# Optimization experiments

Measured on AMD Instinct MI355X. Metric: run time of the kernel, lower is better.

## Reference

```python
"""Hybrid interleaved decoder trunk: 4 post-norm (DeepNorm) layers.

Layer i uses token mixer (i mod 3): 0 = differential attention, 1 = dilated
sliding-window attention (LongNet-style mixture of dilations), 2 = gated linear
attention (GLA, chunked). Every mixer is causal. Every layer is followed by a
dense squared-ReLU MLP. Positional scheme: ALiBi on all softmax heads.
Residual update: x <- LayerNorm(alpha * x + sublayer(x)).

Inputs : x (BATCH, SEQ, D_MODEL) float32 plus per-layer parameters.
Output : (BATCH, SEQ, D_MODEL) float32.
"""
import math
import jax, jax.numpy as jnp
from jax import lax

D_MODEL = 1024
BATCH = 8
SEQ = 4096
DEPTH = 4

N_MIXERS = 3
DA_HEADS = 8
DA_HEAD_DIM = 64
Q_BLOCK = 128
DIL_GROUPS = ((128, 1), (512, 4), (2048, 16))
DIL_HEADS = 8
DIL_HEAD_DIM = 128
DIL_BLOCK = 128
GLA_HEADS = 4
GLA_DK = D_MODEL // 2
GLA_DV = D_MODEL
GLA_GATE_RANK = 16
GLA_TAU = 16.0
GLA_CHUNK = 64
D_FF = 4 * D_MODEL
ALPHA = (2 * DEPTH) ** 0.25
BETA = (8 * DEPTH) ** -0.25
LN_EPS = 1e-5
RMS_EPS = 1e-6


def layer_norm(x, g, b):
    xf = x.astype(jnp.float32)
    mu = jnp.mean(xf, axis=-1, keepdims=True)
    var = jnp.mean(jnp.square(xf - mu), axis=-1, keepdims=True)
    return ((xf - mu) * lax.rsqrt(var + LN_EPS) * g + b).astype(x.dtype)


def rms_norm(x, g):
    xf = x.astype(jnp.float32)
    return (xf * lax.rsqrt(jnp.mean(xf * xf, axis=-1, keepdims=True) + RMS_EPS) * g).astype(x.dtype)


def alibi_slopes(n_heads):
    return 2.0 ** (-8.0 * jnp.arange(1, n_heads + 1, dtype=jnp.float32) / n_heads)


def diff_lambda_init(layer_idx):
    return 0.8 - 0.6 * math.exp(-0.3 * layer_idx)


def diff_attention(x, w_in, lam_q1, lam_k1, lam_q2, lam_k2, subln_g, w_out, lambda_init):
    B, S, _ = x.shape
    H, d = DA_HEADS, DA_HEAD_DIM
    q, k, v = jnp.split(x @ w_in, 3, axis=-1)
    q = q.reshape(B, S, H, 2, d).transpose(0, 2, 3, 1, 4)
    k = k.reshape(B, S, H, 2, d).transpose(0, 2, 3, 1, 4)
    v = v.reshape(B, S, H, 2 * d).transpose(0, 2, 1, 3)
    lam = (jnp.exp(jnp.sum(lam_q1.astype(jnp.float32) * lam_k1.astype(jnp.float32)))
           - jnp.exp(jnp.sum(lam_q2.astype(jnp.float32) * lam_k2.astype(jnp.float32)))
           + lambda_init)
    slopes = alibi_slopes(H)
    scale = d ** -0.5
    outs = []
    for blk in range(S // Q_BLOCK):
        q0 = blk * Q_BLOCK
        kv_len = q0 + Q_BLOCK
        s = jnp.einsum('bhmqd,bhmkd->bhmqk', q[:, :, :, q0:kv_len],
                       k[:, :, :, :kv_len]).astype(jnp.float32) * scale
        dist = (q0 + jnp.arange(Q_BLOCK))[:, None] - jnp.arange(kv_len)[None, :]
        bias = -slopes[:, None, None] * dist.astype(jnp.float32)
        s = jnp.where(dist >= 0, s + bias[None, :, None], -jnp.inf)
        p = jax.nn.softmax(s, axis=-1)
        a = p[:, :, 0] - lam * p[:, :, 1]
        outs.append(jnp.einsum('bhqk,bhkd->bhqd', a.astype(v.dtype), v[:, :, :kv_len]))
    o = jnp.concatenate(outs, axis=2)
    o = rms_norm(o, subln_g) * (1.0 - lambda_init)
    return o.transpose(0, 2, 1, 3).reshape(B, S, H * 2 * d) @ w_out


def strided_window_attention(q, k, v, window, dil, slopes):
    """q,k,v [B,S,H,dh]. Query t attends to t, t-dil, ..., t-window (causal).
    Keys are gathered by stride: position s = l*dil + r goes to phase r, index l,
    so the dilated window becomes a contiguous band of window/dil keys.
    Returns output [B,S,H,dh] and log softmax denominator [B,S,H]."""
    B, S, H, dh = q.shape
    L = S // dil
    W = window // dil
    BLK = DIL_BLOCK
    nb = -(-L // BLK)
    Lp = nb * BLK

    def to_phase(t):
        t = t.reshape(B, L, dil, H, dh).transpose(0, 2, 3, 1, 4)
        return jnp.pad(t, ((0, 0), (0, 0), (0, 0), (0, Lp - L), (0, 0)))

    def with_prev(t):
        t = jnp.pad(t, ((0, 0), (0, 0), (0, 0), (BLK, 0), (0, 0)))
        prev = t[:, :, :, :Lp].reshape(B, dil, H, nb, BLK, dh)
        cur = t[:, :, :, BLK:].reshape(B, dil, H, nb, BLK, dh)
        return jnp.concatenate([prev, cur], axis=4)

    qb = to_phase(q).reshape(B, dil, H, nb, BLK, dh)
    kb = with_prev(to_phase(k))
    vb = with_prev(to_phase(v))
    s = jnp.einsum('brhnqd,brhnkd->brhnqk', qb, kb).astype(jnp.float32) * (dh ** -0.5)
    qi = jnp.arange(BLK)
    kj = jnp.arange(2 * BLK)
    dist = qi[:, None] + BLK - kj[None, :]
    kpos = jnp.arange(nb)[:, None] * BLK + kj[None, :] - BLK
    valid = ((dist >= 0) & (dist <= W))[None] & (kpos >= 0)[:, None, :]
    bias = -slopes[:, None, None] * (dist * dil).astype(jnp.float32)
    s = jnp.where(valid, s + bias[:, None], -jnp.inf)
    lse = jax.nn.logsumexp(s, axis=-1)
    p = jnp.exp(s - lse[..., None])
    o = jnp.einsum('brhnqk,brhnkd->brhnqd', p.astype(vb.dtype), vb)
    o = o.reshape(B, dil, H, Lp, dh)[:, :, :, :L].transpose(0, 3, 1, 2, 4).reshape(B, S, H, dh)
    lse = lse.reshape(B, dil, H, Lp)[..., :L].transpose(0, 3, 1, 2).reshape(B, S, H)
    return o, lse


def dilated_attention(x, w_in, w_out):
    B, S, _ = x.shape
    H, dh = DIL_HEADS, DIL_HEAD_DIM
    G = len(DIL_GROUPS)
    qkv = (x @ w_in).reshape(B, S, G, 3, H, dh)
    slopes = alibi_slopes(H)
    outs, lses = [], []
    for g, (window, dil) in enumerate(DIL_GROUPS):
        o, lse = strided_window_attention(qkv[:, :, g, 0], qkv[:, :, g, 1], qkv[:, :, g, 2],
                                          window, dil, slopes)
        outs.append(o)
        lses.append(lse)
    wts = jax.nn.softmax(jnp.stack(lses, axis=0), axis=0)
    o = jnp.sum(wts[..., None].astype(x.dtype) * jnp.stack(outs, axis=0), axis=0)
    return o.reshape(B, S, H * dh) @ w_out


def gla_attention(x, w_in, w_gate2, b_gate, gnorm_g, w_out):
    B, S, _ = x.shape
    H, C = GLA_HEADS, GLA_CHUNK
    dk, dv = GLA_DK // H, GLA_DV // H
    nc = S // C
    proj = x @ w_in
    q, k, v, r, g_low = jnp.split(
        proj, [GLA_DK, 2 * GLA_DK, 2 * GLA_DK + GLA_DV, 2 * GLA_DK + 2 * GLA_DV], axis=-1)
    log_a = jax.nn.log_sigmoid((g_low @ w_gate2 + b_gate).astype(jnp.float32)) / GLA_TAU

    def chunked(t, d):
        return t.astype(jnp.float32).reshape(B, nc, C, H, d).transpose(1, 0, 3, 2, 4)

    qc = chunked(q, dk) * (dk ** -0.5)
    kc = chunked(k, dk)
    vc = chunked(v, dv)
    bcum = jnp.cumsum(chunked(log_a, dk), axis=3)
    b_last = bcum[:, :, :, -1:]
    q_dec = qc * jnp.exp(bcum)
    k_intra = kc * jnp.exp(-bcum)
    k_state = kc * jnp.exp(b_last - bcum)
    causal = jnp.tril(jnp.ones((C, C), dtype=bool))
    s = jnp.where(causal, jnp.einsum('nbhqd,nbhkd->nbhqk', q_dec, k_intra), 0.0)
    o_intra = jnp.einsum('nbhqk,nbhkd->nbhqd', s, vc)

    def step(state, inp):
        q_c, k_c, v_c, decay = inp
        o = jnp.einsum('bhqd,bhde->bhqe', q_c, state)
        state = state * decay[:, :, 0, :, None] + jnp.einsum('bhkd,bhke->bhde', k_c, v_c)
        return state, o

    state0 = jnp.zeros((B, H, dk, dv), jnp.float32)
    _, o_inter = lax.scan(step, state0, (q_dec, k_state, vc, jnp.exp(b_last)))
    o = rms_norm(o_intra + o_inter, gnorm_g)
    o = o.transpose(1, 0, 3, 2, 4).reshape(B, S, H * dv).astype(x.dtype)
    o = o * jax.nn.silu(r)
    return o @ w_out


def squared_relu_mlp(x, w1, w2):
    return jnp.square(jax.nn.relu(x @ w1)) @ w2


def setup_inputs(seed: int = 0) -> dict:
    key = jax.random.key(seed)
    keys = iter(jax.random.split(key, 96))

    def dense(fan_in, fan_out, scale=1.0):
        return jax.random.normal(next(keys), (fan_in, fan_out), jnp.float32) * (scale * fan_in ** -0.5)

    def gain(n):
        return 1.0 + 0.02 * jax.random.normal(next(keys), (n,), jnp.float32)

    def small(n, scale=0.02):
        return scale * jax.random.normal(next(keys), (n,), jnp.float32)

    inputs = {"x": jax.random.normal(next(keys), (BATCH, SEQ, D_MODEL), jnp.float32)}
    for i in range(DEPTH):
        p = f"l{i}_"
        kind = i % N_MIXERS
        if kind == 0:
            inputs[p + "w_in"] = dense(D_MODEL, 3 * DA_HEADS * 2 * DA_HEAD_DIM)
            inputs[p + "lam_q1"] = small(DA_HEAD_DIM, 0.1)
            inputs[p + "lam_k1"] = small(DA_HEAD_DIM, 0.1)
            inputs[p + "lam_q2"] = small(DA_HEAD_DIM, 0.1)
            inputs[p + "lam_k2"] = small(DA_HEAD_DIM, 0.1)
            inputs[p + "subln_g"] = gain(2 * DA_HEAD_DIM)
            inputs[p + "w_out"] = dense(DA_HEADS * 2 * DA_HEAD_DIM, D_MODEL, BETA)
        elif kind == 1:
            inputs[p + "w_in"] = dense(D_MODEL, len(DIL_GROUPS) * 3 * DIL_HEADS * DIL_HEAD_DIM)
            inputs[p + "w_out"] = dense(DIL_HEADS * DIL_HEAD_DIM, D_MODEL, BETA)
        else:
            inputs[p + "w_in"] = dense(D_MODEL, 2 * GLA_DK + 2 * GLA_DV + GLA_GATE_RANK)
            inputs[p + "w_gate2"] = dense(GLA_GATE_RANK, GLA_DK)
            inputs[p + "b_gate"] = small(GLA_DK, 0.5)
            inputs[p + "gnorm_g"] = gain(GLA_DV // GLA_HEADS)
            inputs[p + "w_out"] = dense(GLA_DV, D_MODEL, BETA)
        inputs[p + "ln1_g"] = gain(D_MODEL)
        inputs[p + "ln1_b"] = small(D_MODEL)
        inputs[p + "w_ff1"] = dense(D_MODEL, D_FF)
        inputs[p + "w_ff2"] = dense(D_FF, D_MODEL, BETA)
        inputs[p + "ln2_g"] = gain(D_MODEL)
        inputs[p + "ln2_b"] = small(D_MODEL)
    return inputs


def reference(x,
              l0_w_in, l0_lam_q1, l0_lam_k1, l0_lam_q2, l0_lam_k2, l0_subln_g, l0_w_out,
              l0_ln1_g, l0_ln1_b, l0_w_ff1, l0_w_ff2, l0_ln2_g, l0_ln2_b,
              l1_w_in, l1_w_out,
              l1_ln1_g, l1_ln1_b, l1_w_ff1, l1_w_ff2, l1_ln2_g, l1_ln2_b,
              l2_w_in, l2_w_gate2, l2_b_gate, l2_gnorm_g, l2_w_out,
              l2_ln1_g, l2_ln1_b, l2_w_ff1, l2_w_ff2, l2_ln2_g, l2_ln2_b,
              l3_w_in, l3_lam_q1, l3_lam_k1, l3_lam_q2, l3_lam_k2, l3_subln_g, l3_w_out,
              l3_ln1_g, l3_ln1_b, l3_w_ff1, l3_w_ff2, l3_ln2_g, l3_ln2_b):
    layer_params = (
        ((l0_w_in, l0_lam_q1, l0_lam_k1, l0_lam_q2, l0_lam_k2, l0_subln_g, l0_w_out),
         (l0_ln1_g, l0_ln1_b, l0_w_ff1, l0_w_ff2, l0_ln2_g, l0_ln2_b)),
        ((l1_w_in, l1_w_out),
         (l1_ln1_g, l1_ln1_b, l1_w_ff1, l1_w_ff2, l1_ln2_g, l1_ln2_b)),
        ((l2_w_in, l2_w_gate2, l2_b_gate, l2_gnorm_g, l2_w_out),
         (l2_ln1_g, l2_ln1_b, l2_w_ff1, l2_w_ff2, l2_ln2_g, l2_ln2_b)),
        ((l3_w_in, l3_lam_q1, l3_lam_k1, l3_lam_q2, l3_lam_k2, l3_subln_g, l3_w_out),
         (l3_ln1_g, l3_ln1_b, l3_w_ff1, l3_w_ff2, l3_ln2_g, l3_ln2_b)),
    )
    for i in range(DEPTH):
        mix_p, (g1, b1, w1, w2, g2, b2) = layer_params[i]
        kind = i % N_MIXERS
        if kind == 0:
            y = diff_attention(x, *mix_p, lambda_init=diff_lambda_init(i))
        elif kind == 1:
            y = dilated_attention(x, *mix_p)
        else:
            y = gla_attention(x, *mix_p)
        x = layer_norm(ALPHA * x + y, g1, b1)
        x = layer_norm(ALPHA * x + squared_relu_mlp(x, w1, w2), g2, b2)
    return x
```

## Files before the change

### kernel.hip

```cpp
#include <hip/hip_runtime.h>
#include <hip/hip_cooperative_groups.h>
#include <cstdio>
namespace cg = cooperative_groups;

#ifndef MULTI_LAUNCH
#define MULTI_LAUNCH 0
#endif

#define REP_MIXG 1
#define REP_FFN1 1
#define REP_DIL0 1
#define REP_GATE 1
#define REP_SCAN 1
#define REP_DIFF 1
#define REP_PREP 1
#define DI __device__ __forceinline__
#define LAS __attribute__((address_space(3)))
typedef unsigned short bf16_t;
typedef short bf16x8 __attribute__((ext_vector_type(8)));
typedef short s16x4 __attribute__((ext_vector_type(4)));
typedef float f32x2 __attribute__((ext_vector_type(2)));
typedef float f32x4 __attribute__((ext_vector_type(4)));
typedef float f32x16 __attribute__((ext_vector_type(16)));
typedef unsigned u32x2 __attribute__((ext_vector_type(2)));
typedef unsigned u32x4 __attribute__((ext_vector_type(4)));
typedef __bf16 bf2_t __attribute__((ext_vector_type(2)));

constexpr int M_TOK = 32768, DM = 1024, SEQ = 4096, NPH = 35;
constexpr float LOG2E = 1.4426950408889634f;
constexpr float ALPHA_RES = 1.681792830507429f;
constexpr size_t MiB = 1024 * 1024;
constexpr size_t XB_OFF = 0, WB_OFF = 64 * MiB, SCR_OFF = 104 * MiB, BAR_OFF = 491 * MiB, WS_NEED = 492 * MiB;
constexpr int LDS_PHASE_BYTES = 131072, LDS_BYTES = LDS_PHASE_BYTES + 256;

struct Params {
    const float* in[46];
    float* out;
    unsigned char* ws;
    int ph_lo, ph_hi;
};

DI unsigned pk2(float lo, float hi) { f32x2 f = {lo, hi}; bf2_t v = __builtin_convertvector(f, bf2_t); return __builtin_bit_cast(unsigned, v); }
DI bf16_t f2bf(float x) { return (bf16_t)(pk2(x, 0.f) & 0xffffu); }
DI float bf2f(bf16_t v) { return __uint_as_float(((unsigned)v) << 16); }
DI float wave_sum(float v) {
#pragma unroll
    for (int o = 1; o < 64; o <<= 1) v += __shfl_xor(v, o);
    return v;
}
DI int mk_tid(int wv) { int w = wv; asm volatile("" : "+s"(w)); int l = __builtin_amdgcn_mbcnt_hi(~0u, __builtin_amdgcn_mbcnt_lo(~0u, 0u)); asm volatile("" : "+v"(l)); return w * 64 + l; }
DI unsigned char* opq(unsigned char* p) { asm volatile("" : "+s"(p)); return p; }
DI int opaque_bid() { int b = blockIdx.x; asm volatile("" : "+s"(b)); return b; }
DI float fexp2(float x) { return __builtin_amdgcn_exp2f(x); }
DI int crow(int i, int hh) { return (i & 3) + 8 * (i >> 2) + 4 * hh; }
#define MFMA32(a, b, c) __builtin_amdgcn_mfma_f32_32x32x16_bf16((a), (b), (c), 0, 0, 0)
DI bf16x8 cat44(s16x4 lo, s16x4 hi) { return __builtin_shufflevector(lo, hi, 0, 1, 2, 3, 4, 5, 6, 7); }
DI bf16x8 pack8(const f32x16& x, int s) {
    u32x4 w;
    w.x = pk2(x[8 * s + 0], x[8 * s + 1]); w.y = pk2(x[8 * s + 2], x[8 * s + 3]);
    w.z = pk2(x[8 * s + 4], x[8 * s + 5]); w.w = pk2(x[8 * s + 6], x[8 * s + 7]);
    return __builtin_bit_cast(bf16x8, w);
}
DI f32x16 zero16() { f32x16 z; for (int i = 0; i < 16; ++i) z[i] = 0.f; return z; }

constexpr int BM = 256, BK = 64, HALF = 128, HTB = HALF * BK * 2, NXCD = 8, WGM = 8;
DI int lds_byte(int r, int c) { const int st = (r >> 4) * 2 + (c >> 5), rr = r & 15, cc = c & 31, ob = rr * 64 + cc * 2; return st * 1024 + (ob ^ (((ob >> 9) & 1) << 5)); }
DI void stage_rc(int b, int& R, int& C) { const int st = b / 1024, sb = b % 1024, swz = sb ^ (((sb >> 9) & 1) << 5); R = (st >> 1) * 16 + swz / 64; C = (st & 1) * 32 + (swz % 64) / 2; }
DI int perm32(int rho) { const int n = rho >> 4, i = rho & 15; return 8 * (i >> 2) + 4 * n + (i & 3); }

struct Unit { int pm, pn; };
struct GemmD { const bf16_t* A; const bf16_t* Bt; int lda, ldb, K, nM, nN, dil, L; };
struct StaticOrder {
    int nM, nN, nwg, G, c;
    DI void init(int nM_, int nN_, int G_, int c_) { nM = nM_; nN = nN_; nwg = nM * nN; G = G_; c = c_; }
    DI bool next(int i, Unit& u) const {
        const long Lx = (long)i * G + c; if (Lx >= nwg) return false;
        int wgid = (int)Lx; { const int q = nwg / NXCD, r = nwg % NXCD, xcd = wgid % NXCD, off = wgid / NXCD; wgid = (xcd < r ? xcd * (q + 1) : r * (q + 1) + (xcd - r) * q) + off; }
        const int nig = WGM * nN, gid = wgid / nig, fm = gid * WGM, gsz = (nM - fm) < WGM ? (nM - fm) : WGM;
        u.pm = fm + ((wgid % nig) % gsz); u.pn = (wgid % nig) / gsz; return true;
    }
};

template <int ACT  > struct EpiBf16 {
    static constexpr bool PERM = true;
    bf16_t* O; size_t ldc;
    DI void operator()(const f32x4 (&acc)[2][2][4][2], const Unit& u, int wr, int wc, int fr, int fq) const {
        const int row0 = u.pm * BM + wr * 64 + fr; const int col0 = u.pn * BM + wc * 32 + 8 * fq;
#pragma unroll
        for (int ai = 0; ai < 2; ++ai)
#pragma unroll
            for (int m = 0; m < 4; ++m) { bf16_t* rowp = O + (size_t)(row0 + ai * HALF + m * 16) * ldc + col0;
#pragma unroll
                for (int bj = 0; bj < 2; ++bj) { f32x4 v0 = acc[ai][bj][m][0], v1 = acc[ai][bj][m][1];
                    if (ACT == 1) {
#pragma unroll
                        for (int j = 0; j < 4; ++j) { float a = fmaxf(v0[j], 0.f), b = fmaxf(v1[j], 0.f); v0[j] = a * a; v1[j] = b * b; } }
                    u32x4 w; w.x = pk2(v0[0], v0[1]); w.y = pk2(v0[2], v0[3]); w.z = pk2(v1[0], v1[1]); w.w = pk2(v1[2], v1[3]);
                    *(u32x4*)(rowp + bj * HALF) = w; } }
    }
};
struct EpiRes {
    static constexpr bool PERM = true;
    const bf16_t* res; bf16_t* out;
    DI void operator()(const f32x4 (&acc)[2][2][4][2], const Unit& u, int wr, int wc, int fr, int fq) const {
        const int row0 = u.pm * BM + wr * 64 + fr, col0 = u.pn * BM + wc * 32 + 8 * fq;
#pragma unroll
        for (int ai = 0; ai < 2; ++ai)
#pragma unroll
            for (int m = 0; m < 4; ++m) { const size_t ro = (size_t)(row0 + ai * HALF + m * 16) * DM + col0;
#pragma unroll
                for (int bj = 0; bj < 2; ++bj) { const u32x4 r = *(const u32x4*)(res + ro + bj * HALF);
                    const f32x4 v0 = acc[ai][bj][m][0], v1 = acc[ai][bj][m][1];
                    u32x4 w;
                    w.x = pk2(__uint_as_float(r.x << 16) * ALPHA_RES + v0[0], __uint_as_float(r.x & 0xffff0000u) * ALPHA_RES + v0[1]);
                    w.y = pk2(__uint_as_float(r.y << 16) * ALPHA_RES + v0[2], __uint_as_float(r.y & 0xffff0000u) * ALPHA_RES + v0[3]);
                    w.z = pk2(__uint_as_float(r.z << 16) * ALPHA_RES + v1[0], __uint_as_float(r.z & 0xffff0000u) * ALPHA_RES + v1[1]);
                    w.w = pk2(__uint_as_float(r.w << 16) * ALPHA_RES + v1[2], __uint_as_float(r.w & 0xffff0000u) * ALPHA_RES + v1[3]);
                    *(u32x4*)(out + ro + bj * HALF) = w; } }
    }
};

template <class Epi>
DI void gemm_phase(int wv, LAS unsigned char* lds, const GemmD g, const Epi& E) {
    const int tid = mk_tid(wv), wid = __builtin_amdgcn_readfirstlane(tid >> 6), lane = tid & 63, wr = wid >> 2, wc = wid & 3, fr = lane & 15, fq = lane >> 4;
    const int K = g.K, nt = K / BK;
    const int ldbe = g.ldb * g.dil;
    unsigned voffA[2], voffB[2];
#pragma unroll
    for (int i = 0; i < 2; ++i) { int R, C; stage_rc(tid * 16 + i * 8192, R, C); const int Rb = Epi::PERM ? ((R & ~31) + perm32(R & 31)) : R;
        voffA[i] = (unsigned)(R * g.lda + C) * 2u; voffB[i] = (unsigned)(Rb * ldbe + C) * 2u; }
    const size_t kstep = (size_t)(BK * 2);
    const size_t hstepA = (size_t)HALF * g.lda * 2, hstepB = (size_t)HALF * ldbe * 2;
    const unsigned ldsw = (unsigned)wid * 1024u;
    const int aoff = lds_byte(wr * 64 + fr, fq * 8), boff = lds_byte(wc * 32 + fr, fq * 8);
// ... 111 lines not shown
        int r = it;
        if (r < I0) { transpose_item(w_in, 1024, ldw_in, nin / 32, wb, scr, r, lane); continue; } r -= I0;
        if (r < I1) { transpose_item(w_out, 1024, 1024, 32, wb_out, scr, r, lane); continue; } r -= I1;
        if (r < I2) { transpose_item(w1, 1024, 4096, 128, wb_1, scr, r, lane); continue; } r -= I2;
        transpose_item(w2, 4096, 1024, 32, wb_2, scr, r, lane);
    }
}
DI void xconvert(int wv, const float* x, bf16_t* xb) {
    const size_t n8 = (size_t)M_TOK * DM / 8;
    const size_t st_ = (size_t)gridDim.x * 512;
    for (size_t i = (size_t)opaque_bid() * 512 + mk_tid(wv); i < n8; i += 4 * st_) {
        f32x4 a[4], b[4];
#pragma unroll
        for (int u = 0; u < 4; ++u) { const size_t j = (i + u * st_ < n8) ? i + u * st_ : i; a[u] = ((const f32x4*)x)[2 * j]; b[u] = ((const f32x4*)x)[2 * j + 1]; }
#pragma unroll
        for (int u = 0; u < 4; ++u) if (i + u * st_ < n8) { u32x4 w; w.x = pk2(a[u].x, a[u].y); w.y = pk2(a[u].z, a[u].w); w.z = pk2(b[u].x, b[u].y); w.w = pk2(b[u].z, b[u].w);
            ((u32x4*)xb)[i + u * st_] = w; }
    }
}
DI void ln_phase(int wv, const bf16_t* y, float* xo, const float* g, const float* bta, bf16_t* xb) {
    const int tid = mk_tid(wv), wid = tid >> 6, lane = tid & 63; const int bid = opaque_bid();
    f32x4 gv[4], bv[4];
#pragma unroll
    for (int j = 0; j < 2; ++j) { gv[2 * j] = *(const f32x4*)(g + j * 512 + lane * 8); gv[2 * j + 1] = *(const f32x4*)(g + j * 512 + lane * 8 + 4);
                                  bv[2 * j] = *(const f32x4*)(bta + j * 512 + lane * 8); bv[2 * j + 1] = *(const f32x4*)(bta + j * 512 + lane * 8 + 4); }
    const int nw = gridDim.x * 8;
    constexpr int R = 4;
    for (int row0 = bid * 8 + wid; row0 < M_TOK; row0 += R * nw) {
        u32x4 raw[R][2], rsd[R][2];
#pragma unroll
        for (int r = 0; r < R; ++r) { const int row = (row0 + r * nw < M_TOK) ? row0 + r * nw : row0;
#pragma unroll
            for (int j = 0; j < 2; ++j) { raw[r][j] = *(const u32x4*)(y + (size_t)row * DM + j * 512 + lane * 8); rsd[r][j] = *(const u32x4*)(xb + (size_t)row * DM + j * 512 + lane * 8); } }
#pragma unroll
        for (int r = 0; r < R; ++r) {
            const int row = row0 + r * nw;
            if (row < M_TOK) {
                f32x4 v[4];
#pragma unroll
                for (int j = 0; j < 2; ++j) { const u32x4 q = raw[r][j], x_ = rsd[r][j];
                    v[2 * j] = (f32x4){__uint_as_float(q.x << 16), __uint_as_float(q.x & 0xffff0000u), __uint_as_float(q.y << 16), __uint_as_float(q.y & 0xffff0000u)}
                             + (f32x4){__uint_as_float(x_.x << 16), __uint_as_float(x_.x & 0xffff0000u), __uint_as_float(x_.y << 16), __uint_as_float(x_.y & 0xffff0000u)} * ALPHA_RES;
                    v[2 * j + 1] = (f32x4){__uint_as_float(q.z << 16), __uint_as_float(q.z & 0xffff0000u), __uint_as_float(q.w << 16), __uint_as_float(q.w & 0xffff0000u)}
                                 + (f32x4){__uint_as_float(x_.z << 16), __uint_as_float(x_.z & 0xffff0000u), __uint_as_float(x_.w << 16), __uint_as_float(x_.w & 0xffff0000u)} * ALPHA_RES; }
                float s_ = 0.f;
#pragma unroll
                for (int j = 0; j < 4; ++j) s_ += (v[j].x + v[j].y) + (v[j].z + v[j].w);
                const float mean = wave_sum(s_) * (1.f / DM); float s2 = 0.f;
#pragma unroll
                for (int j = 0; j < 4; ++j) { v[j] = v[j] - mean; s2 += (v[j].x * v[j].x + v[j].y * v[j].y) + (v[j].z * v[j].z + v[j].w * v[j].w); }
                const float rstd = 1.f / sqrtf(wave_sum(s2) * (1.f / DM) + 1e-5f);
#pragma unroll
                for (int j = 0; j < 2; ++j) { const f32x4 y0 = v[2 * j] * rstd * gv[2 * j] + bv[2 * j], y1 = v[2 * j + 1] * rstd * gv[2 * j + 1] + bv[2 * j + 1];
                    if (xo) { *(f32x4*)(xo + (size_t)row * DM + j * 512 + lane * 8) = y0; *(f32x4*)(xo + (size_t)row * DM + j * 512 + lane * 8 + 4) = y1; }
                    u32x4 w; w.x = pk2(y0.x, y0.y); w.y = pk2(y0.z, y0.w); w.z = pk2(y1.x, y1.y); w.w = pk2(y1.z, y1.w);
                    *(u32x4*)(xb + (size_t)row * DM + j * 512 + lane * 8) = w; }
            }
        }
    }
}

constexpr int DA_KP = 272, DA_VP = 144, DA_KB = 64 * DA_KP, DA_BUF = DA_KB + 128 * DA_VP;
DI void diff_attn_phase(int wv, LAS unsigned char* lds, const bf16_t* qk, const bf16_t* vt, bf16_t* ob, const float* lq1, const float* lk1, const float* lq2, const float* lk2,
                        const float* subg, int layer_idx) {
    const int tid = mk_tid(wv), wid = __builtin_amdgcn_readfirstlane(tid >> 6), lane = tid & 63, rr = lane & 31, hh = lane >> 5; const int bid = opaque_bid();
    const int map = wid >> 2, qsub = wid & 3;
    int li_ = layer_idx; asm volatile("" : "+s"(li_)); const float lambda_init = (li_ == 0) ? 0.2f : 0.5560582041f;
    const float d1 = wave_sum(lq1[lane] * lk1[lane]), d2 = wave_sum(lq2[lane] * lk2[lane]);
    const float lam = expf(d1) - expf(d2) + lambda_init;
    LAS float* xch = (LAS float*)lds;
    const float c1 = 0.125f * LOG2E;
    const int prr = (rr & 0x13) | ((rr & 4) << 1) | ((rr & 8) >> 1);
    const int koff = prr * DA_KP + (map * 64 + hh * 8) * 2;
    const int voff = DA_KB + rr * DA_VP + hh * 16;
    const int krow0 = tid >> 4, kch = tid & 15, vrow0 = tid >> 3, vch = tid & 7;
    const int kst_off = krow0 * DA_KP + kch * 16, vst_off = DA_KB + vrow0 * DA_VP + vch * 16;
    for (int it = bid; it < 2048; it += gridDim.x) {
        const int rho = it >> 8, j = it & 255, grp = j >> 6, bh = j & 63;
        const int qb = 28 - 4 * rho + ((rho & 1) ? grp : 3 - grp);
        const int b = bh >> 3, hd = bh & 7;
        const int q0 = qb * 128 + qsub * 32, nkt = 2 * qb + 2, qpos = q0 + rr;
        const float slope2 = exp2f(-(float)(hd + 1)) * LOG2E;
        const bf16_t* qkb = qk + (size_t)b * SEQ * 2048;
        bf16x8 qf[4];
#pragma unroll
        for (int ks = 0; ks < 4; ++ks) qf[ks] = *(const bf16x8*)(qkb + (size_t)(q0 + rr) * 2048 + hd * 128 + map * 64 + ks * 16 + hh * 8);
        const bf16_t* kg = qkb + 1024 + hd * 128 + kch * 8 + (size_t)krow0 * 2048;
        const bf16_t* vg = vt + (size_t)(hd * 128 + vrow0) * M_TOK + (size_t)b * SEQ + vch * 8;
        float cb[16];
#pragma unroll
        for (int i = 0; i < 16; ++i) cb[i] = slope2 * (float)((i & 7) + 16 * (i >> 3));
        f32x16 O[4];
#pragma unroll
        for (int d = 0; d < 4; ++d) O[d] = zero16();
        float m = -INFINITY, l = 0.f;
        u32x4 gk[2], gv[2];
#pragma unroll
        for (int i = 0; i < 2; ++i) { gk[i] = *(const u32x4*)(kg + (size_t)i * 32 * 2048); gv[i] = *(const u32x4*)(vg + (size_t)i * 64 * M_TOK); }
#pragma unroll
        for (int i = 0; i < 2; ++i) { *(LAS u32x4*)(lds + kst_off + i * 32 * DA_KP) = gk[i]; *(LAS u32x4*)(lds + vst_off + i * 64 * DA_VP) = gv[i]; }
        __syncthreads();
        for (int t = 0; t < nkt; ++t) {
            const int key0 = t * 64;
            const bool more = (t + 1 < nkt);
            if (more) {
#pragma unroll
                for (int i = 0; i < 2; ++i) { gk[i] = *(const u32x4*)(kg + (size_t)(key0 + 64 + i * 32) * 2048); gv[i] = *(const u32x4*)(vg + (size_t)i * 64 * M_TOK + key0 + 64); } }
            LAS unsigned char* buf = lds + (t & 1) * DA_BUF;
            if (key0 <= q0 + 31) {
                f32x16 S0 = zero16(), S1 = zero16();
                {
                    bf16x8 kf[2][4];
#pragma unroll
                    for (int sub = 0; sub < 2; ++sub)
#pragma unroll
                        for (int ks = 0; ks < 4; ++ks) kf[sub][ks] = *(const LAS bf16x8*)(buf + koff + sub * 32 * DA_KP + ks * 32);
#pragma unroll
                    for (int ks = 0; ks < 4; ++ks) { S0 = MFMA32(kf[0][ks], qf[ks], S0); S1 = MFMA32(kf[1][ks], qf[ks], S1); }
                }
                __builtin_amdgcn_sched_barrier(0);
                bf16x8 vf[4][2];
#pragma unroll
                for (int d = 0; d < 4; ++d)
#pragma unroll
                    for (int s2 = 0; s2 < 2; ++s2) vf[d][s2] = *(const LAS bf16x8*)(buf + voff + d * 32 * DA_VP + (16 * s2) * 2);
                const float base = slope2 * (float)(key0 + 8 * hh - qpos), b32 = 32.f * slope2;
#pragma unroll
                for (int i = 0; i < 16; ++i) { S0[i] = S0[i] * c1 + cb[i]; S1[i] = S1[i] * c1 + cb[i]; }
                if (key0 + 63 > q0) {
                    const int kq = qpos - key0 - 8 * hh;
#pragma unroll
                    for (int i = 0; i < 16; ++i) { const int ko = (i & 7) + 16 * (i >> 3); S0[i] = (ko > kq) ? -INFINITY : S0[i]; S1[i] = (ko + 32 > kq) ? -INFINITY : S1[i]; }
                }
                float mx = -INFINITY, mx1 = -INFINITY;
#pragma unroll
                for (int i = 0; i < 16; ++i) { mx = fmaxf(mx, S0[i]); mx1 = fmaxf(mx1, S1[i]); }
                mx = fmaxf(mx, mx1 + b32) + base;
                mx = fmaxf(mx, __shfl_xor(mx, 32));
                {
                    const float mn = fmaxf(m, mx), alpha = fexp2(m - mn); m = mn; l *= alpha;
#pragma unroll
                    for (int d = 0; d < 4; ++d) O[d] = O[d] * alpha;
                }
                const float off = base - m, off1 = off + b32;
                float ps = 0.f;
#pragma unroll
                for (int i = 0; i < 16; ++i) { S0[i] = fexp2(S0[i] + off); S1[i] = fexp2(S1[i] + off1); ps += S0[i] + S1[i]; }
                l += ps;
                const bf16x8 p0 = pack8(S0, 0), p1 = pack8(S0, 1), p2 = pack8(S1, 0), p3 = pack8(S1, 1);
                __builtin_amdgcn_sched_barrier(0);
#pragma unroll
                for (int d = 0; d < 4; ++d) { O[d] = MFMA32(vf[d][0], p0, O[d]); O[d] = MFMA32(vf[d][1], p1, O[d]); }
                __builtin_amdgcn_sched_barrier(0);
#pragma unroll
                for (int d = 0; d < 4; ++d)
#pragma unroll
                    for (int s2 = 0; s2 < 2; ++s2) vf[d][s2] = *(const LAS bf16x8*)(buf + voff + d * 32 * DA_VP + (32 + 16 * s2) * 2);
#pragma unroll
                for (int d = 0; d < 4; ++d) { O[d] = MFMA32(vf[d][0], p2, O[d]); O[d] = MFMA32(vf[d][1], p3, O[d]); }
            }
            if (more) {
                LAS unsigned char* nb = lds + ((t + 1) & 1) * DA_BUF;
#pragma unroll
                for (int i = 0; i < 2; ++i) { *(LAS u32x4*)(nb + kst_off + i * 32 * DA_KP) = gk[i]; *(LAS u32x4*)(nb + vst_off + i * 64 * DA_VP) = gv[i]; } }
            __syncthreads();
        }
        const float lt = l + __shfl_xor(l, 32), inv = 1.f / lt;
        if (map == 1) { const float f = lam * inv;
#pragma unroll
            for (int d = 0; d < 4; ++d)
#pragma unroll
                for (int i = 0; i < 16; ++i) xch[((qsub * 4 + d) * 16 + i) * 64 + lane] = O[d][i] * f; }
        __syncthreads();
        if (map == 0) {
            float ss = 0.f;
#pragma unroll
            for (int d = 0; d < 4; ++d)
#pragma unroll
                for (int i = 0; i < 16; ++i) { const float o = O[d][i] * inv - xch[((qsub * 4 + d) * 16 + i) * 64 + lane]; O[d][i] = o; ss += o * o; }
            ss += __shfl_xor(ss, 32);
            const float rn = (1.f / sqrtf(ss * (1.f / 128.f) + 1e-6f)) * (1.f - lambda_init);
            bf16_t* orow = ob + (size_t)(b * SEQ + q0 + rr) * 1024 + hd * 128;
#pragma unroll
            for (int d = 0; d < 4; ++d)
#pragma unroll
                for (int gq = 0; gq < 4; ++gq) { const int dv0 = d * 32 + 8 * gq + 4 * hh; const f32x4 g4 = *(const f32x4*)(subg + dv0);
                    u32x2 w; w.x = pk2(O[d][4 * gq] * rn * g4.x, O[d][4 * gq + 1] * rn * g4.y); w.y = pk2(O[d][4 * gq + 2] * rn * g4.z, O[d][4 * gq + 3] * rn * g4.w);
                    *(u32x2*)(orow + dv0) = w; }
        }
        __syncthreads();
    }
}

DI void dil_attn_phase(int wv, const bf16_t* qk, const bf16_t* vt, float* oacc, float* stats, bf16_t* ob, int g, int dil) {
    const int tid = mk_tid(wv), wid = __builtin_amdgcn_readfirstlane(tid >> 6), lane = tid & 63, rr = lane & 31, hh = lane >> 5; const int bid = opaque_bid();
    const int L = SEQ / dil, ntl = L / 32; const int prr = (rr & 0x13) | ((rr & 4) << 1) | ((rr & 8) >> 1);
    const float c1 = 0.08838834764831845f * LOG2E;
    for (int task = bid * 8 + wid; task < 8192; task += gridDim.x * 8) {
        const int lt = task % ntl; int t2 = task / ntl; const int head = t2 & 7; t2 >>= 3; const int rph = t2 % dil, b = t2 / dil;
        const int l0 = lt * 32;
        const float slope2d = exp2f(-(float)(head + 1)) * LOG2E * (float)dil;
// ... 158 lines not shown
            SCAN_LOADC(cn, nvA, nkA, nqB, ndc); \
            LAS float* rb = red + ((c) & 1) * (5 * 2 * 16 * 64); \
            { f32x16 O0 = zero16(), O1 = zero16(); \
              _Pragma("unroll") for (int s_ = 0; s_ < 2; ++s_) { const bf16x8 stA = pack8(St, s_); O0 = MFMA32(stA, qB[2 * s_], O0); O1 = MFMA32(stA, qB[2 * s_ + 1], O1); } \
              LAS float* wp = rb + (wid * 2 * 16) * 64 + lane; \
              _Pragma("unroll") for (int i = 0; i < 16; ++i) { wp[i * 64] = O0[i]; wp[(16 + i) * 64] = O1[i]; } } \
            _Pragma("unroll") for (int gq = 0; gq < 4; ++gq) { St[4 * gq] *= dc[gq].x; St[4 * gq + 1] *= dc[gq].y; St[4 * gq + 2] *= dc[gq].z; St[4 * gq + 3] *= dc[gq].w; } \
            _Pragma("unroll") for (int ks = 0; ks < 4; ++ks) St = MFMA32(kA[ks], vA[ks], St); \
            SCAN_BAR(); \
            { const size_t T0 = (size_t)b * SEQ + (c) * 64; \
              _Pragma("unroll") for (int g2 = 0; g2 < 2; ++g2) { const int gq = 2 * (wid & 1) + g2; f32x4 acc = {0.f, 0.f, 0.f, 0.f}; \
                _Pragma("unroll") for (int sl = 0; sl < 5; ++sl) \
                    _Pragma("unroll") for (int e = 0; e < 4; ++e) acc[e] += rb[((sl * 2 + qt) * 16 + 4 * gq + e) * 64 + lane]; \
                *(f32x4*)(obuf + (T0 + qt * 32 + rr) * 1024 + hd * 256 + dvs * 32 + 8 * gq + 4 * hh) = acc; } } } while (0)
            SCAN_LOADC(0, vA, kA, qB, dc);
#pragma nounroll
            for (int c = 0; c < 64; c += 2) {
                SCAN_BODYC(c, vA, kA, qB, dc, nvA, nkA, nqB, ndc);
                SCAN_BODYC(c + 1, nvA, nkA, nqB, ndc, vA, kA, qB, dc);
            }
#undef SCAN_BODYC
#undef SCAN_LOADC
        } else if (wid == 4) {
            const bf16_t* sb0 = sbuf + ((size_t)b * 4 + hd) * 64 * 4096; const unsigned ls = (unsigned)(rr * 64 + 8 * hh);
            bf16x8 vA[4], sB[6], nvA[4], nsB[6];
#define SCAN_LOADI(c_, vA_, sB_) do { \
            _Pragma("unroll") for (int ks = 0; ks < 4; ++ks) vA_[ks] = *(const bf16x8*)(vrow + (lv + (unsigned)((c_) * 64 + 16 * ks))); \
            _Pragma("unroll") for (int ks = 0; ks < 2; ++ks) sB_[ks] = *(const bf16x8*)(sb0 + (ls + (unsigned)((c_) * 4096 + 16 * ks))); \
            _Pragma("unroll") for (int ks = 0; ks < 4; ++ks) sB_[2 + ks] = *(const bf16x8*)(sb0 + (ls + (unsigned)((c_) * 4096 + 32 * 64 + 16 * ks))); } while (0)
#define SCAN_BODYI(c, vA, sB, nvA, nsB) do { \
            const int cn = (c) < 63 ? (c) + 1 : 63; \
            SCAN_LOADI(cn, nvA, nsB); \
            LAS float* rb = red + ((c) & 1) * (5 * 2 * 16 * 64); \
            f32x16 O0 = zero16(), O1 = zero16(); \
            O0 = MFMA32(vA[0], sB[0], O0); O0 = MFMA32(vA[1], sB[1], O0); \
            _Pragma("unroll") for (int ks = 0; ks < 4; ++ks) O1 = MFMA32(vA[ks], sB[2 + ks], O1); \
            LAS float* wp = rb + (4 * 2 * 16) * 64 + lane; \
            _Pragma("unroll") for (int i = 0; i < 16; ++i) { wp[i * 64] = O0[i]; wp[(16 + i) * 64] = O1[i]; } \
            SCAN_BAR(); } while (0)
            SCAN_LOADI(0, vA, sB);
#pragma nounroll
            for (int c = 0; c < 64; c += 2) {
                SCAN_BODYI(c, vA, sB, nvA, nsB);
                SCAN_BODYI(c + 1, nvA, nsB, vA, sB);
            }
#undef SCAN_BODYI
#undef SCAN_LOADI
        } else {
#pragma nounroll
            for (int c = 0; c < 64; ++c) SCAN_BAR();
        }
        __syncthreads();
    }
}
#undef SCAN_BAR
DI void gla_finish_phase(int wv, const float* obuf, const bf16_t* rb, const float* gn, bf16_t* ob) {
    const int tid = mk_tid(wv), wid = tid >> 6, lane = tid & 63; const int bid = opaque_bid();
    const f32x4 g4 = ((const f32x4*)gn)[lane];
    const int nw = gridDim.x * 8;
    for (int row0 = bid * 8 + wid; row0 < M_TOK; row0 += 2 * nw) {
        f32x4 v[2][4]; u32x2 rw[2][4];
#pragma unroll
        for (int u = 0; u < 2; ++u) { const int row = (row0 + u * nw < M_TOK) ? row0 + u * nw : row0;
#pragma unroll
            for (int i = 0; i < 4; ++i) { v[u][i] = ((const f32x4*)(obuf + (size_t)row * 1024))[lane + 64 * i]; rw[u][i] = ((const u32x2*)(rb + (size_t)row * 1024))[lane + 64 * i]; } }
#pragma unroll
        for (int u = 0; u < 2; ++u) { const int row = row0 + u * nw; if (row < M_TOK) {
#pragma unroll
            for (int i = 0; i < 4; ++i) {
                const f32x4 x = v[u][i];
                const float ss = wave_sum((x.x * x.x + x.y * x.y) + (x.z * x.z + x.w * x.w));
                const float rn = 1.f / sqrtf(ss * (1.f / 256.f) + 1e-6f);
                const u32x2 r_ = rw[u][i];
                const float r0 = __uint_as_float(r_.x << 16), r1 = __uint_as_float(r_.x & 0xffff0000u), r2 = __uint_as_float(r_.y << 16), r3 = __uint_as_float(r_.y & 0xffff0000u);
                const float s0 = r0 / (1.f + expf(-r0)), s1 = r1 / (1.f + expf(-r1)), s2 = r2 / (1.f + expf(-r2)), s3 = r3 / (1.f + expf(-r3));
                u32x2 w; w.x = pk2(x.x * rn * g4.x * s0, x.y * rn * g4.y * s1); w.y = pk2(x.z * rn * g4.z * s2, x.w * rn * g4.w * s3);
                ((u32x2*)(ob + (size_t)row * 1024))[lane + 64 * i] = w;
            } } }
    }
}

DI unsigned xcc_id() { return (unsigned)__builtin_amdgcn_s_getreg((3 << 11) | 20) & 0xFu; }
DI void grid_barrier(int wv, unsigned* bar_, unsigned k, LAS unsigned* stash) {
    unsigned* bar = (unsigned*)opq((unsigned char*)bar_);
    asm volatile("s_waitcnt vmcnt(0) lgkmcnt(0)" ::: "memory");
    __syncthreads();
    if (mk_tid(wv) == 0) {
        const unsigned xcc = xcc_id(), nx = stash[0], nxcc = stash[1];
        const unsigned old = __hip_atomic_fetch_add(bar + 64 * (17 + xcc), 1u, __ATOMIC_RELAXED, __HIP_MEMORY_SCOPE_AGENT);
        if (old == k * nx - 1u) {
            __builtin_amdgcn_fence(__ATOMIC_RELEASE, "agent");
            asm volatile("s_waitcnt vmcnt(0)" ::: "memory");
            const unsigned old2 = __hip_atomic_fetch_add(bar + 64 * 33, 1u, __ATOMIC_RELAXED, __HIP_MEMORY_SCOPE_AGENT);
            if (old2 == k * nxcc - 1u) __hip_atomic_store(bar + 64 * 34, k, __ATOMIC_RELAXED, __HIP_MEMORY_SCOPE_AGENT);
        }
        while (__hip_atomic_load(bar + 64 * 34, __ATOMIC_RELAXED, __HIP_MEMORY_SCOPE_AGENT) < k) __builtin_amdgcn_s_sleep(2);
        __builtin_amdgcn_fence(__ATOMIC_ACQUIRE, "agent");
        asm volatile("s_waitcnt vmcnt(0)" ::: "memory");
    }
    __syncthreads();
}

__global__ void __launch_bounds__(512) mega(Params p) {
    extern __shared__ __attribute__((aligned(16))) unsigned char shm[];
    LAS unsigned char* lds = (LAS unsigned char*)shm;
    cg::grid_group grid = cg::this_grid();
    const int wv = __builtin_amdgcn_readfirstlane((int)threadIdx.x >> 6);
    int ph = 0; unsigned nbar = 0;
    LAS unsigned* stash = (LAS unsigned*)(lds + LDS_PHASE_BYTES);
#define xb ((bf16_t*)(opq(p.ws) + XB_OFF))
#define wb ((bf16_t*)(opq(p.ws) + WB_OFF))
#define scr (opq(p.ws) + SCR_OFF)
#define barctr ((unsigned*)(opq(p.ws) + BAR_OFF))
#define STT ((float*)(opq(p.ws) + BAR_OFF + 65536))
    float* X = p.out;
    if (mk_tid(wv) == 0) __hip_atomic_fetch_add(barctr + 64 * (1 + xcc_id()), 1u, __ATOMIC_RELAXED, __HIP_MEMORY_SCOPE_AGENT);
#define PH_BEGIN if (ph >= p.ph_lo && ph < p.ph_hi) {
#define PH_END   if (ph + 1 < p.ph_hi) { if (ph == p.ph_lo) { grid.sync(); \
        if (mk_tid(wv) == 0) { unsigned nx_ = __hip_atomic_load(barctr + 64 * (1 + xcc_id()), __ATOMIC_RELAXED, __HIP_MEMORY_SCOPE_AGENT), nxcc_ = 0; \
            for (int x_ = 0; x_ < 16; ++x_) nxcc_ += __hip_atomic_load(barctr + 64 * (1 + x_), __ATOMIC_RELAXED, __HIP_MEMORY_SCOPE_AGENT) != 0u ? 1u : 0u; \
            stash[0] = nx_; stash[1] = nxcc_; } } \
        else { ++nbar; grid_barrier(wv, barctr, nbar, stash); } } } ++ph;
    PH_BEGIN
        xconvert(wv, p.in[0], xb);
        wprep_layer(wv, lds, p, 0, wb);
    PH_END
#pragma nounroll
    for (int layer = 0; layer < 4; ++layer) {
        const int kind = layer % 3, ib = layer_base(layer), wo = wout_idx(layer);
        const int nin = kind == 1 ? 9216 : 3072;
        bf16_t* wb_out = wb + (size_t)nin * 1024; bf16_t* wb_1 = wb_out + 1024 * 1024; bf16_t* wb_2 = wb_1 + 4096 * 1024;
        bf16_t* QK = (bf16_t*)scr;
        bf16_t* VT = (bf16_t*)(scr + (kind == 2 ? 192 : 128) * MiB);
        bf16_t* OB = (bf16_t*)(scr + 192 * MiB);
        float* OACC = (float*)(scr + 256 * MiB); float* STATS = (float*)(scr + 384 * MiB);
        bf16_t* KI = (bf16_t*)(scr + 64 * MiB); float* OBUF = (float*)scr; bf16_t* RB = (bf16_t*)(scr + 128 * MiB);
        bf16_t* QD = (bf16_t*)(scr + 256 * MiB); bf16_t* KST = (bf16_t*)(scr + 288 * MiB); bf16_t* SB = (bf16_t*)(scr + 320 * MiB); float* DEC = (float*)(scr + 336 * MiB);
        bf16_t* H = (bf16_t*)scr;
        const int ng = kind == 1 ? 3 : 1;
#pragma nounroll
        for (int g = 0; g < ng; ++g) {
            const int dil = kind == 1 ? (g == 0 ? 1 : g == 1 ? 4 : 16) : 1;
            PH_BEGIN
                const int ngemm = kind == 2 ? 3 : 2;
#pragma nounroll
                for (int rep = 0; rep < REP_MIXG; ++rep)
#pragma nounroll
                for (int gi = 0; gi < ngemm; ++gi) {
                    GemmD d; EpiBf16<0> E;
                    d.K = 1024; d.dil = 1; d.L = 4096;
                    const bf16_t* wg_ = wb + (size_t)g * 3072 * 1024;
                    const bool isvt = (gi == ngemm - 1);
                    if (!isvt) {
                        d.A = xb; d.lda = 1024; d.ldb = 1024; d.nM = 128;
                        if (kind == 2) { d.Bt = wg_ + (size_t)(gi == 0 ? 0 : 2048) * 1024; d.nN = 4; E.O = gi == 0 ? QK : RB; E.ldc = 1024; }
                        else { d.Bt = wg_; d.nN = 8; E.O = QK; E.ldc = 2048; }
                    } else {
                        d.A = wg_ + (size_t)(kind == 2 ? 1024 : 2048) * 1024; d.lda = 1024; d.nM = 4;
                        d.Bt = xb; d.ldb = 1024; d.nN = 128; d.dil = dil; d.L = 4096 / dil; E.O = VT; E.ldc = M_TOK;
                    }
                    gemm_phase(wv, lds, d, E);
                }
            PH_END
            if (kind == 0) {
                PH_BEGIN
                    for (int rep = 0; rep < REP_DIFF; ++rep) diff_attn_phase(wv, lds, QK, VT, OB, p.in[ib + 1], p.in[ib + 2], p.in[ib + 3], p.in[ib + 4], p.in[ib + 5], layer);
                PH_END
            } else if (kind == 1) {
                PH_BEGIN
                    for (int rep = 0; rep < (g == 0 ? REP_DIL0 : 1); ++rep) { if (rep) __syncthreads(); dil_attn_phase(wv, QK, VT, OACC, STATS, OB, g, dil); }
                PH_END
            } else {
                PH_BEGIN
                    for (int rep = 0; rep < REP_GATE; ++rep) { if (rep) __syncthreads(); gla_gate_phase(wv, lds, X, p.in[ib], p.in[ib + 1], p.in[ib + 2], QK, QD, KI, KST, DEC, SB); }
                PH_END
                PH_BEGIN
                    for (int rep = 0; rep < REP_SCAN; ++rep) gla_scan_phase(wv, lds, QD, KST, SB, VT, DEC, OBUF);
                PH_END
                PH_BEGIN
                    gla_finish_phase(wv, OBUF, RB, p.in[ib + 3], OB);
                PH_END
            }
        }
#pragma nounroll
        for (int sub = 0; sub < 2; ++sub) {
            if (sub == 1) {
                PH_BEGIN
                    GemmD d; EpiBf16<1> E;
                    d.A = xb; d.lda = 1024; d.Bt = wb_1; d.ldb = 1024; d.K = 1024; d.nM = 128; d.nN = 16; d.dil = 1; d.L = 4096; E.O = H; E.ldc = 4096;
#pragma nounroll
                    for (int rep = 0; rep < REP_FFN1; ++rep) gemm_phase(wv, lds, d, E);
                PH_END
            }
            PH_BEGIN
                GemmD d; EpiBf16<0> E;
                d.A = sub == 0 ? OB : H; d.lda = sub == 0 ? 1024 : 4096; d.Bt = sub == 0 ? wb_out : wb_2; d.ldb = d.lda; d.K = d.lda; d.nM = 128; d.nN = 4; d.dil = 1; d.L = 4096;
                E.O = (bf16_t*)(scr + 256 * MiB); E.ldc = 1024;
// ... 43 lines not shown
```

Measured before the change: 6.380 ms.

## Split diff-attention loop into unmasked main and masked tail; stage Q in LDS

The differential-attention kernel now stores its Q fragments in LDS and reloads them on each MFMA, instead of keeping them in registers, to relieve VGPR pressure. The key loop is split into an unmasked main loop over fully visible key tiles and a tail loop that keeps the causal mask. In the main loop the V prefetch is moved after the QK MFMAs to spread out global loads. Workspace pointer opacity now goes through an opaque offset instead of an opaque pointer. The cost is extra LDS reads per tile and additional LDS space beyond the two K/V buffers.

```diff
diff --git a/kernel.hip b/kernel.hip
--- a/kernel.hip
+++ b/kernel.hip
@@ -49,7 +49,7 @@
     return v;
 }
 DI int mk_tid(int wv) { int w = wv; asm volatile("" : "+s"(w)); int l = __builtin_amdgcn_mbcnt_hi(~0u, __builtin_amdgcn_mbcnt_lo(~0u, 0u)); asm volatile("" : "+v"(l)); return w * 64 + l; }
-DI unsigned char* opq(unsigned char* p) { asm volatile("" : "+s"(p)); return p; }
+DI size_t opq_off(size_t o) { asm volatile("" : "+s"(o)); return o; }
 DI int opaque_bid() { int b = blockIdx.x; asm volatile("" : "+s"(b)); return b; }
 DI float fexp2(float x) { return __builtin_amdgcn_exp2f(x); }
 DI int crow(int i, int hh) { return (i & 3) + 8 * (i >> 2) + 4 * hh; }
@@ -327,9 +327,9 @@
         const int q0 = qb * 128 + qsub * 32, nkt = 2 * qb + 2, qpos = q0 + rr;
         const float slope2 = exp2f(-(float)(hd + 1)) * LOG2E;
         const bf16_t* qkb = qk + (size_t)b * SEQ * 2048;
-        bf16x8 qf[4];
-#pragma unroll
-        for (int ks = 0; ks < 4; ++ks) qf[ks] = *(const bf16x8*)(qkb + (size_t)(q0 + rr) * 2048 + hd * 128 + map * 64 + ks * 16 + hh * 8);
+        LAS unsigned char* qlds = lds + 2 * DA_BUF + wid * 4096 + lane * 16;
+#pragma unroll
+        for (int ks = 0; ks < 4; ++ks) *(LAS bf16x8*)(qlds + ks * 1024) = *(const bf16x8*)(qkb + (size_t)(q0 + rr) * 2048 + hd * 128 + map * 64 + ks * 16 + hh * 8);
         const bf16_t* kg = qkb + 1024 + hd * 128 + kch * 8 + (size_t)krow0 * 2048;
         const bf16_t* vg = vt + (size_t)(hd * 128 + vrow0) * M_TOK + (size_t)b * SEQ + vch * 8;
         float cb[16];
@@ -345,7 +345,71 @@
 #pragma unroll
         for (int i = 0; i < 2; ++i) { *(LAS u32x4*)(lds + kst_off + i * 32 * DA_KP) = gk[i]; *(LAS u32x4*)(lds + vst_off + i * 64 * DA_VP) = gv[i]; }
         __syncthreads();
-        for (int t = 0; t < nkt; ++t) {
+        const int tmain = 2 * qb;
+#pragma nounroll
+        for (int t = 0; t < tmain; ++t) {
+            const int key0 = t * 64;
+            const bool more = true;
+            if (more) {
+#pragma unroll
+                for (int i = 0; i < 2; ++i) gk[i] = *(const u32x4*)(kg + (size_t)(key0 + 64 + i * 32) * 2048); }
+            LAS unsigned char* buf = lds + (t & 1) * DA_BUF;
+            {
+                f32x16 S0 = zero16(), S1 = zero16();
+                {
+                    bf16x8 kf[2][4];
+#pragma unroll
+                    for (int sub = 0; sub < 2; ++sub)
+#pragma unroll
+                        for (int ks = 0; ks < 4; ++ks) kf[sub][ks] = *(const LAS bf16x8*)(buf + koff + sub * 32 * DA_KP + ks * 32);
+#pragma unroll
+                    for (int ks = 0; ks < 4; ++ks) { const bf16x8 qfr = *(const LAS bf16x8*)(qlds + ks * 1024); S0 = MFMA32(kf[0][ks], qfr, S0); S1 = MFMA32(kf[1][ks], qfr, S1); }
+                }
+                __builtin_amdgcn_sched_barrier(0);
+#pragma unroll
+                for (int i = 0; i < 2; ++i) gv[i] = *(const u32x4*)(vg + (size_t)i * 64 * M_TOK + key0 + 64);
+                bf16x8 vf[4][2];
+#pragma unroll
+                for (int d = 0; d < 4; ++d)
+#pragma unroll
+                    for (int s2 = 0; s2 < 2; ++s2) vf[d][s2] = *(const LAS bf16x8*)(buf + voff + d * 32 * DA_VP + (16 * s2) * 2);
+                const float base = slope2 * (float)(key0 + 8 * hh - qpos), b32 = 32.f * slope2;
+#pragma unroll
+                for (int i = 0; i < 16; ++i) { S0[i] = S0[i] * c1 + cb[i]; S1[i] = S1[i] * c1 + cb[i]; }
+                float mx = -INFINITY, mx1 = -INFINITY;
+#pragma unroll
+                for (int i = 0; i < 16; ++i) { mx = fmaxf(mx, S0[i]); mx1 = fmaxf(mx1, S1[i]); }
+                mx = fmaxf(mx, mx1 + b32) + base;
+                mx = fmaxf(mx, __shfl_xor(mx, 32));
+                {
+                    const float mn = fmaxf(m, mx), alpha = fexp2(m - mn); m = mn; l *= alpha;
+#pragma unroll
+                    for (int d = 0; d < 4; ++d) O[d] = O[d] * alpha;
+                }
+                const float off = base - m, off1 = off + b32;
+                float ps = 0.f;
+#pragma unroll
+                for (int i = 0; i < 16; ++i) { S0[i] = fexp2(S0[i] + off); S1[i] = fexp2(S1[i] + off1); ps += S0[i] + S1[i]; }
+                l += ps;
+                const bf16x8 p0 = pack8(S0, 0), p1 = pack8(S0, 1), p2 = pack8(S1, 0), p3 = pack8(S1, 1);
+                __builtin_amdgcn_sched_barrier(0);
+#pragma unroll
+                for (int d = 0; d < 4; ++d) { O[d] = MFMA32(vf[d][0], p0, O[d]); O[d] = MFMA32(vf[d][1], p1, O[d]); }
+                __builtin_amdgcn_sched_barrier(0);
+#pragma unroll
+                for (int d = 0; d < 4; ++d)
+#pragma unroll
+                    for (int s2 = 0; s2 < 2; ++s2) vf[d][s2] = *(const LAS bf16x8*)(buf + voff + d * 32 * DA_VP + (32 + 16 * s2) * 2);
+#pragma unroll
+                for (int d = 0; d < 4; ++d) { O[d] = MFMA32(vf[d][0], p2, O[d]); O[d] = MFMA32(vf[d][1], p3, O[d]); }
+            }
+            if (more) {
+                LAS unsigned char* nb = lds + ((t + 1) & 1) * DA_BUF;
+#pragma unroll
+                for (int i = 0; i < 2; ++i) { *(LAS u32x4*)(nb + kst_off + i * 32 * DA_KP) = gk[i]; *(LAS u32x4*)(nb + vst_off + i * 64 * DA_VP) = gv[i]; } }
+            __syncthreads();
+        }
+        for (int t = tmain; t < nkt; ++t) {
             const int key0 = t * 64;
             const bool more = (t + 1 < nkt);
             if (more) {
@@ -361,7 +425,7 @@
 #pragma unroll
                         for (int ks = 0; ks < 4; ++ks) kf[sub][ks] = *(const LAS bf16x8*)(buf + koff + sub * 32 * DA_KP + ks * 32);
 #pragma unroll
-                    for (int ks = 0; ks < 4; ++ks) { S0 = MFMA32(kf[0][ks], qf[ks], S0); S1 = MFMA32(kf[1][ks], qf[ks], S1); }
+                    for (int ks = 0; ks < 4; ++ks) { const bf16x8 qfr = *(const LAS bf16x8*)(qlds + ks * 1024); S0 = MFMA32(kf[0][ks], qfr, S0); S1 = MFMA32(kf[1][ks], qfr, S1); }
                 }
                 __builtin_amdgcn_sched_barrier(0);
                 bf16x8 vf[4][2];
@@ -686,7 +750,7 @@
 
 DI unsigned xcc_id() { return (unsigned)__builtin_amdgcn_s_getreg((3 << 11) | 20) & 0xFu; }
 DI void grid_barrier(int wv, unsigned* bar_, unsigned k, LAS unsigned* stash) {
-    unsigned* bar = (unsigned*)opq((unsigned char*)bar_);
+    unsigned* bar = bar_ + opq_off(0);
     asm volatile("s_waitcnt vmcnt(0) lgkmcnt(0)" ::: "memory");
     __syncthreads();
     if (mk_tid(wv) == 0) {
@@ -712,11 +776,11 @@
     const int wv = __builtin_amdgcn_readfirstlane((int)threadIdx.x >> 6);
     int ph = 0; unsigned nbar = 0;
     LAS unsigned* stash = (LAS unsigned*)(lds + LDS_PHASE_BYTES);
-#define xb ((bf16_t*)(opq(p.ws) + XB_OFF))
-#define wb ((bf16_t*)(opq(p.ws) + WB_OFF))
-#define scr (opq(p.ws) + SCR_OFF)
-#define barctr ((unsigned*)(opq(p.ws) + BAR_OFF))
-#define STT ((float*)(opq(p.ws) + BAR_OFF + 65536))
+#define xb ((bf16_t*)(p.ws + opq_off(XB_OFF)))
+#define wb ((bf16_t*)(p.ws + opq_off(WB_OFF)))
+#define scr (p.ws + opq_off(SCR_OFF))
+#define barctr ((unsigned*)(p.ws + opq_off(BAR_OFF)))
+#define STT ((float*)(p.ws + opq_off(BAR_OFF + 65536)))
     float* X = p.out;
     if (mk_tid(wv) == 0) __hip_atomic_fetch_add(barctr + 64 * (1 + xcc_id()), 1u, __ATOMIC_RELAXED, __HIP_MEMORY_SCOPE_AGENT);
 #define PH_BEGIN if (ph >= p.ph_lo && ph < p.ph_hi) {
```

Result: no change. 6.300 ms (-1.3%).
